# Optimization experiments

Hardware: AMD Instinct MI355X
Metric: run time of the kernel (lower is better)

Reference implementation:

```python
import jax
import jax.numpy as jnp
from jax import lax
import numpy as np

D_MODEL = 4096
BATCH = 4
SEQ = 2048
DEPTH = 2

HEAD_DIM = 128
D_MIX = D_MODEL
D_RG = D_MIX // 4
D_NSA = D_MIX // 2
D_HG = D_MIX - D_RG - D_NSA

RG_BLOCKS = D_RG // HEAD_DIM
RG_CONV = 4
RG_C = 8.0

NSA_HEADS = D_NSA // HEAD_DIM
NSA_KV = 2
NSA_GROUP = NSA_HEADS // NSA_KV
CMP_LEN = 32
CMP_STRIDE = 16
CMP_HIDDEN = 256
SEL_LEN = 64
SEL_TOPN = 16
WINDOW = 512
Q_BLOCK = 64

HG_HEADS = D_HG // HEAD_DIM
HG_CHUNK = 64

ALPHA = (2.0 * DEPTH) ** 0.25
BETA = (8.0 * DEPTH) ** -0.25
ADA_SCALE = 0.1
LN_EPS = 1e-5
RMS_EPS = 1e-6
NEG_INF = -1e30
FORCE_SCORE = 1e9

KV_COLS = 2 * NSA_KV * HEAD_DIM
IN_SIZES = (D_RG, D_RG,
            D_NSA, KV_COLS, KV_COLS, KV_COLS, 3 * NSA_HEADS, D_NSA,
            D_HG, D_HG, D_HG, D_HG)
N_IN = sum(IN_SIZES)


def _layer_norm(x, g, b):
    xf = x.astype(jnp.float32)
    mu = jnp.mean(xf, axis=-1, keepdims=True)
    var = jnp.mean(jnp.square(xf - mu), axis=-1, keepdims=True)
    return ((xf - mu) * lax.rsqrt(var + LN_EPS)).astype(x.dtype) * g + b


def _masked_softmax(logits, valid):
    p = jax.nn.softmax(jnp.where(valid, logits, NEG_INF), axis=-1)
    return p * valid


def _alibi_slopes():
    h = np.arange(1, NSA_HEADS + 1, dtype=np.float32)
    s = np.power(np.float32(2.0), -8.0 * h / NSA_HEADS).astype(np.float32)
    return jnp.asarray(s.reshape(NSA_KV, NSA_GROUP))


def _causal_dwconv(x, w, b):
    T = x.shape[1]
    xp = jnp.pad(x, ((0, 0), (RG_CONV - 1, 0), (0, 0)))
    y = b
    for j in range(RG_CONV):
        y = y + xp[:, j:j + T] * w[j]
    return y


def _rg_lru(x, w_a, b_a, w_x, b_x, lam):
    B, T, _ = x.shape
    xb = x.reshape(B, T, RG_BLOCKS, HEAD_DIM)
    r = jax.nn.sigmoid(jnp.einsum('btnd,nde->btne', xb, w_a).reshape(B, T, D_RG) + b_a)
    i = jax.nn.sigmoid(jnp.einsum('btnd,nde->btne', xb, w_x).reshape(B, T, D_RG) + b_x)
    log_a = (-RG_C * jax.nn.softplus(-lam) * r).astype(jnp.float32)
    a = jnp.exp(log_a)
    mult = jnp.sqrt(-jnp.expm1(2.0 * log_a))
    mult = mult.at[:, 0].set(1.0)
    bx = mult * (i * x).astype(jnp.float32)

    def combine(left, right):
        a_l, b_l = left
        a_r, b_r = right
        return a_l * a_r, a_r * b_l + b_r

    _, h = lax.associative_scan(combine, (a, bx), axis=1)
    return h.astype(x.dtype)


def _nsa(q, kv_c, kv_s, kv_w, gate_logits, pe_k, pe_v, w1_k, w2_k, w1_v, w2_v):
    B, T, _ = q.shape
    dt = q.dtype
    f32 = jnp.float32
    G, R, D = NSA_KV, NSA_GROUP, HEAD_DIM
    scale = D ** -0.5
    slopes = _alibi_slopes()
    qh = q.reshape(B, T, G, R, D)

    def kv_split(kv):
        k, v = jnp.split(kv, 2, axis=-1)
        return k.reshape(B, T, G, D), v.reshape(B, T, G, D)

    kc, vc = kv_split(kv_c)
    ks, vs = kv_split(kv_s)
    kw, vw = kv_split(kv_w)
    t_pos = jnp.arange(T)

    n_cmp = (T - CMP_LEN) // CMP_STRIDE + 1
    cmp_idx = np.arange(n_cmp)[:, None] * CMP_STRIDE + np.arange(CMP_LEN)[None, :]

    def compress(k, pe, w1, w2):
        blk = k[:, cmp_idx] + pe[:, None, :]
        blk = blk.transpose(0, 1, 3, 2, 4).reshape(B, n_cmp, G, CMP_LEN * D)
        return jax.nn.silu(blk @ w1) @ w2

    k_cmp = compress(kc, pe_k, w1_k, w2_k)
    v_cmp = compress(vc, pe_v, w1_v, w2_v)
    cmp_end = jnp.asarray(cmp_idx[:, -1])
    d_cmp = (t_pos[:, None] - cmp_end[None, :]).astype(f32)
    lg_cmp = (jnp.einsum('btgrd,bjgd->bgrtj', qh, k_cmp).astype(f32) * scale
              - slopes[None, :, :, None, None] * d_cmp)
    p_cmp = _masked_softmax(lg_cmp, d_cmp >= 0)
    o_cmp = jnp.einsum('bgrtj,bjgd->btgrd', p_cmp.astype(dt), v_cmp)

    n_sel = T // SEL_LEN
    top_n = min(SEL_TOPN, n_sel)
    s_c = np.arange(n_cmp) * CMP_STRIDE
    s_s = np.arange(n_sel) * SEL_LEN
    overlap = np.clip(np.minimum(s_c[:, None] + CMP_LEN, s_s[None, :] + SEL_LEN)
                      - np.maximum(s_c[:, None], s_s[None, :]), 0, None).astype(np.float32) / CMP_LEN
    imp = jnp.einsum('bgrtj,jn->bgtn', p_cmp, jnp.asarray(overlap))
    n_ids = jnp.arange(n_sel)
    cur = t_pos // SEL_LEN
    future = jnp.asarray(s_s)[None, :] > t_pos[:, None]
    forced = (n_ids[None, :] == 0) | (n_ids[None, :] == cur[:, None]) | (n_ids[None, :] == cur[:, None] - 1)
    imp = jnp.where(future, NEG_INF, jnp.where(forced, FORCE_SCORE, imp))
    _, sel_idx = lax.top_k(imp, top_n)

    n_qb = T // Q_BLOCK
    q_blocks = qh.reshape(B, n_qb, Q_BLOCK, G, R, D).transpose(1, 0, 2, 3, 4, 5)
    idx_blocks = sel_idx.reshape(B, G, n_qb, Q_BLOCK, top_n).transpose(2, 0, 1, 3, 4)
    ks_blk = ks.reshape(B, n_sel, SEL_LEN, G, D).transpose(0, 3, 1, 2, 4)
    vs_blk = vs.reshape(B, n_sel, SEL_LEN, G, D).transpose(0, 3, 1, 2, 4)
    kw_pad = jnp.pad(kw, ((0, 0), (WINDOW, 0), (0, 0), (0, 0)))
    vw_pad = jnp.pad(vw, ((0, 0), (WINDOW, 0), (0, 0), (0, 0)))
    b_ix = jnp.arange(B)[:, None, None, None]
    g_ix = jnp.arange(G)[None, :, None, None]
    n_keys = top_n * SEL_LEN

    def block_fn(args):
        qb, idx, qb_i = args
        q0 = qb_i * Q_BLOCK
        tq = q0 + jnp.arange(Q_BLOCK)
        kg = ks_blk[b_ix, g_ix, idx]
        vg = vs_blk[b_ix, g_ix, idx]
        pos = idx[..., None] * SEL_LEN + jnp.arange(SEL_LEN)
        d_sel = (tq[None, None, :, None, None] - pos).reshape(B, G, 1, Q_BLOCK, n_keys).astype(f32)
        lg = jnp.einsum('bqgrd,bgqnld->bgrqnl', qb, kg).reshape(B, G, R, Q_BLOCK, n_keys).astype(f32) * scale
        p_sel = _masked_softmax(lg - slopes[None, :, :, None, None] * d_sel, d_sel >= 0)
        o_sel = jnp.einsum('bgrqk,bgqkd->bqgrd', p_sel.astype(dt), vg.reshape(B, G, Q_BLOCK, n_keys, D))
        kwin = lax.dynamic_slice_in_dim(kw_pad, q0, WINDOW + Q_BLOCK, axis=1)
        vwin = lax.dynamic_slice_in_dim(vw_pad, q0, WINDOW + Q_BLOCK, axis=1)
        kpos = q0 - WINDOW + jnp.arange(WINDOW + Q_BLOCK)
        d_win = tq[:, None] - kpos[None, :]
        valid = (d_win >= 0) & (d_win < WINDOW) & (kpos[None, :] >= 0)
        lw = (jnp.einsum('bqgrd,bkgd->bgrqk', qb, kwin).astype(f32) * scale
              - slopes[None, :, :, None, None] * d_win.astype(f32))
        p_win = _masked_softmax(lw, valid)
        o_win = jnp.einsum('bgrqk,bkgd->bqgrd', p_win.astype(dt), vwin)
        return o_sel, o_win

    o_sel, o_win = lax.map(block_fn, (q_blocks, idx_blocks, jnp.arange(n_qb)))
    o_sel = o_sel.transpose(1, 0, 2, 3, 4, 5).reshape(B, T, G, R, D)
    o_win = o_win.transpose(1, 0, 2, 3, 4, 5).reshape(B, T, G, R, D)

    g = jax.nn.sigmoid(gate_logits.reshape(B, T, G, R, 3))
    o = g[..., 0:1] * o_cmp + g[..., 1:2] * o_sel + g[..., 2:3] * o_win
    return o.reshape(B, T, D_NSA)


def _hgrn2(q, f_logit, v, out_gate, lb, norm_g):
    B, T, _ = q.shape
    dt = q.dtype
    f32 = jnp.float32
    n_ch = T // HG_CHUNK
    z = f_logit.astype(f32)
    lb = lb.astype(f32)
    log_f = jnp.logaddexp(jnp.log(lb), jnp.log1p(-lb) + jax.nn.log_sigmoid(z))
    k = (1.0 - lb) * jax.nn.sigmoid(-z)
    qs = jax.nn.silu(q.astype(f32))

    def chunks(a):
        return a.reshape(B, n_ch, HG_CHUNK, HG_HEADS, HEAD_DIM).transpose(1, 0, 2, 3, 4)

    qc, kc, vc, lfc = chunks(qs), chunks(k), chunks(v.astype(f32)), chunks(log_f)
    causal = jnp.tril(jnp.ones((HG_CHUNK, HG_CHUNK), dtype=bool))

    def step(S, inp):
        q_, k_, v_, lf = inp
        b = jnp.cumsum(lf, axis=1)
        b_last = b[:, -1]
        o_inter = jnp.einsum('bthk,bhkv->bthv', q_ * jnp.exp(b), S)
        diff = b[:, :, None] - b[:, None, :]
        decay = jnp.exp(jnp.where(causal[None, :, :, None, None], diff, -jnp.inf))
        A = jnp.einsum('bthk,btshk->bhts', q_, decay * k_[:, None])
        o_intra = jnp.einsum('bhts,bshv->bthv', A, v_)
        S = S * jnp.exp(b_last)[..., None] + jnp.einsum('bshk,bshv->bhkv', k_ * jnp.exp(b_last[:, None] - b), v_)
        return S, o_inter + o_intra

    S0 = jnp.zeros((B, HG_HEADS, HEAD_DIM, HEAD_DIM), f32)
    _, o = lax.scan(step, S0, (qc, kc, vc, lfc))
    o = o.transpose(1, 0, 2, 3, 4).reshape(B, T, HG_HEADS, HEAD_DIM)
    o = o * lax.rsqrt(jnp.mean(o * o, axis=-1, keepdims=True) + RMS_EPS) * norm_g.astype(f32)
    return (o.reshape(B, T, D_HG) * jax.nn.silu(out_gate.astype(f32))).astype(dt)


def setup_inputs(seed: int = 0) -> dict:
    key = jax.random.key(seed)
    ks = jax.random.split(key, 24)
    f32 = jnp.float32

    def nrm(k, shape, s):
        return jax.random.normal(k, shape, f32) * s

    a0 = jax.random.uniform(ks[11], (DEPTH, D_RG), f32, 0.9, 0.999) ** (1.0 / RG_C)
    return {
        "x": nrm(ks[0], (BATCH, SEQ, D_MODEL), 1.0),
        "c": nrm(ks[1], (BATCH, D_MODEL), 1.0),
        "w_ada": nrm(ks[2], (DEPTH, D_MODEL, 3 * D_MODEL), ADA_SCALE * D_MODEL ** -0.5),
        "b_ada": nrm(ks[3], (DEPTH, 3 * D_MODEL), 0.02),
        "w_in": nrm(ks[4], (DEPTH, D_MODEL, N_IN), D_MODEL ** -0.5),
        "rg_conv_w": nrm(ks[5], (DEPTH, RG_CONV, D_RG), RG_CONV ** -0.5),
        "rg_conv_b": nrm(ks[6], (DEPTH, D_RG), 0.02),
        "rg_w_a": nrm(ks[7], (DEPTH, RG_BLOCKS, HEAD_DIM, HEAD_DIM), HEAD_DIM ** -0.5),
        "rg_b_a": nrm(ks[8], (DEPTH, D_RG), 0.02),
        "rg_w_x": nrm(ks[9], (DEPTH, RG_BLOCKS, HEAD_DIM, HEAD_DIM), HEAD_DIM ** -0.5),
        "rg_b_x": nrm(ks[10], (DEPTH, D_RG), 0.02),
        "rg_lambda": jnp.log(a0) - jnp.log1p(-a0),
        "nsa_pe_k": nrm(ks[12], (DEPTH, CMP_LEN, HEAD_DIM), 0.1),
        "nsa_pe_v": nrm(ks[13], (DEPTH, CMP_LEN, HEAD_DIM), 0.1),
        "nsa_cmp_w1_k": nrm(ks[14], (DEPTH, CMP_LEN * HEAD_DIM, CMP_HIDDEN), (CMP_LEN * HEAD_DIM) ** -0.5),
# ... rest of the reference not shown
```

## Files before the change

### kernel.hip

```cpp
#include <hip/hip_runtime.h>
#include <cstdio>
#include <cstdint>
#define MK_SPLIT 0
#define PROBE_DUP -1
namespace pg8 {
#define PG8_LAS __attribute__((address_space(3)))
typedef unsigned short bf16_t;
typedef short bf16x8 __attribute__((ext_vector_type(8)));
typedef float f32x4 __attribute__((ext_vector_type(4)));
typedef unsigned u32x4 __attribute__((ext_vector_type(4)));
constexpr int BM = 256, BK = 64, HALF = 128, HTB = HALF * BK * 2  , STAGE_BYTES = 8 * HTB, NXCD = 8, WGM = 8;

__host__ __device__ __forceinline__ int lds_byte(int r, int c) { const int st = (r >> 4) * 2 + (c >> 5), rr = r & 15, cc = c & 31, ob = rr * 64 + cc * 2; return st * 1024 + (ob ^ (((ob >> 9) & 1) << 5)); }
__host__ __device__ __forceinline__ void stage_rc(int b, int& R, int& C) { const int st = b / 1024, sb = b % 1024, swz = sb ^ (((sb >> 9) & 1) << 5); R = (st >> 1) * 16 + swz / 64; C = (st & 1) * 32 + (swz % 64) / 2; }
__host__ __device__ __forceinline__ int perm32(int rho) { const int n = rho >> 4, i = rho & 15; return 8 * (i >> 2) + 4 * n + (i & 3); }

struct Unit { int pm, pn; };
struct Gemm { const bf16_t* A; const bf16_t* Bt; int M, N, K; };

struct StaticOrder {
    int nM, nN, nwg, G, c;
    __host__ __device__ void init(int M, int N, int G_, int c_) { nM = M / BM; nN = N / BM; nwg = nM * nN; G = G_; c = c_; }
    __host__ __device__ bool next(int i, Unit& u) const {
        const long L = (long)i * G + c; if (L >= nwg) return false;
// ... 675 lines not shown
    {
        const int I = F.wave & 1, vt = F.wave >> 1;
        f32x16 o = {};
#pragma unroll
        for (int s = 0; s < 8; ++s) o = mfma32(*(const LAS bf16x8*)(qi + (32 * I + r32) * 136 + 16 * s + 8 * hi), *(const LAS bf16x8*)(sT + (32 * vt + r32) * 136 + 16 * s + 8 * hi), o);
#pragma unroll
        for (int s = 0; s < 4; ++s) if (s < 2 * (I + 1)) o = mfma32(*(const LAS bf16x8*)(Abf + (32 * I + r32) * 72 + 16 * s + 8 * hi), *(const LAS bf16x8*)(vT + (32 * vt + r32) * 72 + 16 * s + 8 * hi), o);
#pragma unroll
        for (int r = 0; r < 16; ++r) { float ss = o[r] * o[r];
            ss += __shfl_xor(ss, 1); ss += __shfl_xor(ss, 2); ss += __shfl_xor(ss, 4); ss += __shfl_xor(ss, 8); ss += __shfl_xor(ss, 16);
            if (r32 == 0) ssq[(32 * I + crow(r, hi)) * 4 + vt] = ss; }
        __syncthreads();
        const int v = 32 * vt + r32; const float ng = F.in[19][l * 128 + v];
        bf16* Y = ws_bf(F, WS_YCAT);
#pragma unroll
        for (int r = 0; r < 16; ++r) { const int t = 32 * I + crow(r, hi);
            const float tot = (ssq[t * 4] + ssq[t * 4 + 1]) + (ssq[t * 4 + 2] + ssq[t * 4 + 3]);
            const float rs = 1.0f / sqrtf(tot * (1.0f / 128.0f) + RMS_EPS);
            const size_t row = (size_t)b * SEQ + 64 * c + t;
            const float gt = silu(bf2f(P[row * NPAD + PC_HGG + h * 128 + v]));
            Y[row * DM + 3072 + h * 128 + v] = (bf16)f2bf(o[r] * rs * ng * gt); }
    }
    __syncthreads();
}

__device__ __forceinline__ void cmp_item(Frame& F, int l, int item) {
    const int kv = item >> 6, rt = item & 63;
    const int arow = F.lane & 15, kq = F.lane >> 4;
    LAS float* slots = (LAS float*)F.lds;
    LAS bf16* hbf = (LAS bf16*)(F.lds + 65536);
    const bf16* P = ws_bf(F, WS_P);
    int rho = rt * 16 + arow; if (rho > 1015) rho = 1015;
    const int b = rho / 254, rem = rho - b * 254, j = rem >> 1, g = rem & 1;
    const bf16* xrow = P + ((size_t)b * SEQ + 16 * j) * NPAD + PC_KVC + kv * 256 + g * 128;
    const bf16* W1T = ws_bf(F, WS_W1T) + (size_t)(l * 2 + kv) * 256 * 4096;
    const float* pe = (kv ? F.in[13] : F.in[12]) + l * 32 * 128;
    f32x4 acc[16];
#pragma unroll
    for (int n = 0; n < 16; ++n) acc[n] = (f32x4){0.f, 0.f, 0.f, 0.f};
    for (int li = 0; li < 4; ++li) { const int lidx = 4 * F.wave + li;
#pragma unroll
        for (int ds = 0; ds < 4; ++ds) { const int d = 32 * ds + 8 * kq;
            const v4u xa = *(const GAS v4u*)(xrow + (size_t)lidx * NPAD + d);
            const f32x4 p0 = *(const GAS f32x4*)(pe + lidx * 128 + d), p1 = *(const GAS f32x4*)(pe + lidx * 128 + d + 4);
            v4u aw; aw.x = pk2(bflo(xa.x) + p0[0], bfhi(xa.x) + p0[1]); aw.y = pk2(bflo(xa.y) + p0[2], bfhi(xa.y) + p0[3]);
            aw.z = pk2(bflo(xa.z) + p1[0], bfhi(xa.z) + p1[1]); aw.w = pk2(bflo(xa.w) + p1[2], bfhi(xa.w) + p1[3]);
            const bf16x8 a = as_bf16x8(aw); const int kbase = lidx * 128 + d;
#pragma unroll
            for (int n = 0; n < 16; ++n) { const bf16x8 bb = *(const GAS bf16x8*)(W1T + (size_t)(16 * n + arow) * 4096 + kbase); acc[n] = mfma16(a, bb, acc[n]); }
        } }
    if (F.wave >= 4) {
#pragma unroll
        for (int n = 0; n < 16; ++n)
#pragma unroll
            for (int rg = 0; rg < 4; ++rg) slots[((F.wave - 4) * 16 + 4 * kq + rg) * 256 + 16 * n + arow] = acc[n][rg]; }
    __syncthreads();
    if (F.wave < 4) {
#pragma unroll
        for (int n = 0; n < 16; ++n)
#pragma unroll
            for (int rg = 0; rg < 4; ++rg) slots[(F.wave * 16 + 4 * kq + rg) * 256 + 16 * n + arow] += acc[n][rg]; }
    __syncthreads();
#pragma unroll
    for (int e = 0; e < 8; ++e) { const int idx = F.tid * 8 + e; const float s = (slots[idx] + slots[4096 + idx]) + (slots[8192 + idx] + slots[12288 + idx]);
        hbf[(idx >> 8) * 264 + (idx & 255)] = (bf16)f2bf(silu(s)); }
    __syncthreads();
    {
        const bf16* W2T = ws_bf(F, WS_W2T) + (size_t)(l * 2 + kv) * 128 * 256;
        f32x4 a2 = {0.f, 0.f, 0.f, 0.f};
#pragma unroll
        for (int ks = 0; ks < 8; ++ks) { const bf16x8 a = *(const LAS bf16x8*)(hbf + arow * 264 + 32 * ks + 8 * kq);
            const bf16x8 bb = *(const GAS bf16x8*)(W2T + (size_t)(16 * F.wave + arow) * 256 + 32 * ks + 8 * kq); a2 = mfma16(a, bb, a2); }
        bf16* CMP = ws_bf(F, kv ? WS_VCMP : WS_KCMP);
#pragma unroll
        for (int rg = 0; rg < 4; ++rg) { const int rho2 = rt * 16 + 4 * kq + rg;
            if (rho2 < 1016) { const int b2 = rho2 / 254, rem2 = rho2 - b2 * 254, j2 = rem2 >> 1, g2 = rem2 & 1;
                CMP[((size_t)(b2 * 2 + g2) * 128 + j2) * 128 + 16 * F.wave + arow] = (bf16)f2bf(a2[rg]); } }
    }
    __syncthreads();
}

#define KSWZ(row, colB) ((row) * 256 + ((colB) ^ (((row) & 7) << 4)))
__device__ __forceinline__ int v_st(int k, int c) { const int kk = (k & ~0xC) | ((k & 4) << 1) | ((k & 8) >> 1); return ((kk >> 3) * 4 + (c >> 5)) * 512 + ((kk & 7) * 32 + (c & 31)) * 2; }
__device__ __forceinline__ int v_rd_base(int lane) { return ((lane & 3) << 3) | (((lane >> 2) & 3) << 6) | (((lane >> 4) & 1) << 5) | (((lane >> 5) & 1) << 8); }
constexpr int v_rd_off(int d0, int ks, int half) { return d0 * 512 + ks * 4096 + half * 2048; }
template <int OFF> __device__ __forceinline__ s16x4 tr_read(int vb) {
    s16x4 r; asm volatile("ds_read_b64_tr_b16 %0, %1 offset:%2" : "=&v"(r) : "v"(vb), "i"(OFF) : "memory"); return r;
}
template <int D0> __device__ __forceinline__ void pv_one(f32x16& od, int vb, bf16x8 pa0, bf16x8 pa1, bf16x8 pa2, bf16x8 pa3) {
    const s16x4 l0 = tr_read<v_rd_off(D0, 0, 0)>(vb), h0 = tr_read<v_rd_off(D0, 0, 1)>(vb), l1 = tr_read<v_rd_off(D0, 1, 0)>(vb), h1 = tr_read<v_rd_off(D0, 1, 1)>(vb);
    const s16x4 l2 = tr_read<v_rd_off(D0, 2, 0)>(vb), h2 = tr_read<v_rd_off(D0, 2, 1)>(vb), l3 = tr_read<v_rd_off(D0, 3, 0)>(vb), h3 = tr_read<v_rd_off(D0, 3, 1)>(vb);
    asm volatile("s_waitcnt lgkmcnt(0)" ::: "memory"); SBAR();
#define PK(L, H) (bf16x8){L[0], L[1], L[2], L[3], H[0], H[1], H[2], H[3]}
    od = mfma32(pa0, PK(l0, h0), od);
    od = mfma32(pa1, PK(l1, h1), od);
    od = mfma32(pa2, PK(l2, h2), od);
    od = mfma32(pa3, PK(l3, h3), od);
#undef PK
}
__device__ __forceinline__ void pv_d0(f32x16* o, int vb, bf16x8 pa0, bf16x8 pa1, bf16x8 pa2, bf16x8 pa3) {
    pv_one<0>(o[0], vb, pa0, pa1, pa2, pa3); pv_one<1>(o[1], vb, pa0, pa1, pa2, pa3); pv_one<2>(o[2], vb, pa0, pa1, pa2, pa3); pv_one<3>(o[3], vb, pa0, pa1, pa2, pa3);
}
__device__ __forceinline__ void qkt(f32x16& p0, f32x16& p1, const LAS char* Ks, const bf16x8* qr, int r32, int hi) {
    p0 = f32x16{}; p1 = f32x16{};
#pragma unroll
    for (int d0 = 0; d0 < 8; ++d0) { const int cb = (d0 * 16 + hi * 8) * 2;
        const bf16x8 b0 = *(const LAS bf16x8*)(Ks + KSWZ(r32, cb));
        const bf16x8 b1 = *(const LAS bf16x8*)(Ks + KSWZ(32 + r32, cb));
        p0 = mfma32(b0, qr[d0], p0);
        p1 = mfma32(b1, qr[d0], p1); }
}
__device__ __forceinline__ void p_to_frag(const f32x16& p0, const f32x16& p1, bf16x8& pa0, bf16x8& pa1, bf16x8& pa2, bf16x8& pa3) {
#define PK4(P, BASE, OUT) do { unsigned a0 = cvtpk(P[BASE + 0], P[BASE + 1]), a1 = cvtpk(P[BASE + 2], P[BASE + 3]);   \
    unsigned b0 = cvtpk(P[BASE + 4], P[BASE + 5]), b1 = cvtpk(P[BASE + 6], P[BASE + 7]);                              \
    auto r0 = __builtin_amdgcn_permlane32_swap(a0, b0, false, false); auto r1 = __builtin_amdgcn_permlane32_swap(a1, b1, false, false); \
    v4u w = {r0[0], r1[0], r0[1], r1[1]}; OUT = as_bf16x8(w); } while (0)
    PK4(p0, 0, pa0); PK4(p0, 8, pa1); PK4(p1, 0, pa2); PK4(p1, 8, pa3);
#undef PK4
}
__device__ __forceinline__ float half_swap_max(float v) { auto rr = __builtin_amdgcn_permlane32_swap(__float_as_uint(v), __float_as_uint(v), false, false); return fmaxf(__uint_as_float(rr[0]), __uint_as_float(rr[1])); }
__device__ __forceinline__ float half_swap_sum(float v) { auto rr = __builtin_amdgcn_permlane32_swap(__float_as_uint(v), __float_as_uint(v), false, false); return __uint_as_float(rr[0]) + __uint_as_float(rr[1]); }

struct KVRegs { v4u k0, k1, v0, v1; };
__device__ __forceinline__ void kv_load(KVRegs& R, const bf16* Kg, const bf16* Vg, size_t ld, int sr, int sc) {
    R.k0 = *(const GAS v4u*)(Kg + (size_t)sr * ld + sc); R.k1 = *(const GAS v4u*)(Kg + (size_t)(32 + sr) * ld + sc);
    R.v0 = *(const GAS v4u*)(Vg + (size_t)sr * ld + sc); R.v1 = *(const GAS v4u*)(Vg + (size_t)(32 + sr) * ld + sc);
}
__device__ __forceinline__ void kv_write(const KVRegs& R, LAS char* Kl, LAS char* Vl, int sr, int sc) {
    *(LAS v4u*)(Kl + KSWZ(sr, sc * 2)) = R.k0; *(LAS v4u*)(Kl + KSWZ(32 + sr, sc * 2)) = R.k1;
    *(LAS v4u*)(Vl + v_st(sr, sc)) = R.v0; *(LAS v4u*)(Vl + v_st(32 + sr, sc)) = R.v1;
}
constexpr int koff(int r) { return (r & 3) + 8 * (r >> 2); }
template <int MODE>
__device__ __forceinline__ void sm_tile(f32x16& p0, f32x16& p1, int dist0, bool rowsel, float C1, float C2, float& m, float& l, float& alpha) {
    float pmax = -1e30f;
#pragma unroll
    for (int r = 0; r < 16; ++r) { const int d = dist0 - koff(r); const bool ok = (MODE == 0) ? (rowsel && d >= 0) : (d >= 0 && d < WINDOW);
        const float lg = ok ? fmaf(p0[r], C1, -C2 * (float)d) : -1e30f; p0[r] = lg; pmax = fmaxf(pmax, lg); }
#pragma unroll
    for (int r = 0; r < 16; ++r) { const int d = dist0 - 32 - koff(r); const bool ok = (MODE == 0) ? (rowsel && d >= 0) : (d >= 0 && d < WINDOW);
        const float lg = ok ? fmaf(p1[r], C1, -C2 * (float)d) : -1e30f; p1[r] = lg; pmax = fmaxf(pmax, lg); }
    pmax = half_swap_max(pmax);
    const float mn = fmaxf(m, pmax);
    alpha = __builtin_amdgcn_exp2f(m - mn);
    const float mref = (mn < -1e29f) ? 0.f : mn;
    float ps = 0.f;
#pragma unroll
    for (int r = 0; r < 16; ++r) { p0[r] = __builtin_amdgcn_exp2f(p0[r] - mref); ps += p0[r]; }
#pragma unroll
    for (int r = 0; r < 16; ++r) { p1[r] = __builtin_amdgcn_exp2f(p1[r] - mref); ps += p1[r]; }
    ps = half_swap_sum(ps);
    l = l * alpha + ps; m = mn;
}
__device__ __forceinline__ void sm_tile_fast(f32x16& p0, f32x16& p1, float base, float C1, float C2, float& m, float& l, float& alpha) {
    float pmax = -1e30f;
#pragma unroll
    for (int r = 0; r < 16; ++r) { const float lg = fmaf(p0[r], C1, fmaf((float)koff(r), C2, base)); p0[r] = lg; pmax = fmaxf(pmax, lg); }
#pragma unroll
    for (int r = 0; r < 16; ++r) { const float lg = fmaf(p1[r], C1, fmaf((float)(koff(r) + 32), C2, base)); p1[r] = lg; pmax = fmaxf(pmax, lg); }
    pmax = half_swap_max(pmax);
    const float mn = fmaxf(m, pmax);
    alpha = __builtin_amdgcn_exp2f(m - mn);
    const float mref = (mn < -1e29f) ? 0.f : mn;
    float ps = 0.f;
#pragma unroll
    for (int r = 0; r < 16; ++r) { p0[r] = __builtin_amdgcn_exp2f(p0[r] - mref); ps += p0[r]; }
#pragma unroll
    for (int r = 0; r < 16; ++r) { p1[r] = __builtin_amdgcn_exp2f(p1[r] - mref); ps += p1[r]; }
    ps = half_swap_sum(ps);
    l = l * alpha + ps; m = mn;
}
__device__ __forceinline__ void o_rescale(f32x16* o, float a, LAS float* al_l, int r32, int hi) {
    if (__any(a < 1.0f)) { if (hi == 0) al_l[r32] = a; LDS_WAIT();
#pragma unroll
        for (int r = 0; r < 16; ++r) { const float s = al_l[crow(r, hi)];
#pragma unroll
            for (int d = 0; d < 4; ++d) o[d][r] *= s; }
        LDS_WAIT(); }
}
__device__ __forceinline__ void row_bcast16(float v, float* out16, LAS float* li_l, int r32, int hi) {
    if (hi == 0) li_l[r32] = v; LDS_WAIT();
#pragma unroll
    for (int r = 0; r < 16; ++r) out16[r] = li_l[crow(r, hi)];
    LDS_WAIT();
}

__device__ __forceinline__ void nsa_cmp_item(Frame& F, int l, int item) {
    const int qb = item & 31, g = (item >> 5) & 1, b = item >> 6, q0 = 64 * qb;
    const int ntile = (4 * qb + 3) > 64 ? 2 : 1;
    LAS char* Kl = (LAS char*)F.lds; LAS char* Vl = Kl + 32768;
    LAS float* wsf = (LAS float*)(F.lds + 65536) + F.wave * 64;
    LAS float* impP = (LAS float*)(F.lds + 67584);
    const bf16* P = ws_bf(F, WS_P);
    const int r32 = F.lane & 31, hi = F.lane >> 5;
    {   const int sr = F.tid >> 4, sc = (F.tid & 15) * 8;
        const bf16* KC = ws_bf(F, WS_KCMP) + (size_t)(b * 2 + g) * 128 * 128; const bf16* VC = ws_bf(F, WS_VCMP) + (size_t)(b * 2 + g) * 128 * 128;
        for (int tl = 0; tl < ntile; ++tl) { KVRegs R; kv_load(R, KC + tl * 64 * 128, VC + tl * 64 * 128, 128, sr, sc); kv_write(R, Kl + tl * 16384, Vl + tl * 16384, sr, sc); } }
    __syncthreads();
    const int hg = g * 8 + F.wave;
    const float slope = exp2f(-0.5f * (float)(hg + 1));
    const int vb0 = (int)(uintptr_t)Vl + v_rd_base(F.lane);
    float* OACC = ws_f(F, WS_OACC);
    for (int qh = 0; qh < 2; ++qh) {
        const int t = q0 + 32 * qh + r32; const size_t row = (size_t)b * SEQ + t;
        bf16x8 qr[8];
#pragma unroll
        for (int d0 = 0; d0 < 8; ++d0) qr[d0] = *(const GAS bf16x8*)(P + row * NPAD + PC_Q + hg * 128 + 16 * d0 + 8 * hi);
        f32x16 p0, p1, p2, p3;
        qkt(p0, p1, Kl, qr, r32, hi);
        if (ntile == 2) qkt(p2, p3, Kl + 16384, qr, r32, hi); else { p2 = f32x16{}; p3 = f32x16{}; }
        const int base0 = t - 31 - 64 * hi; float mx = -1e30f;
#define LG(Pv, SH) _Pragma("unroll") for (int r = 0; r < 16; ++r) { const int d = base0 - (SH) - 16 * koff(r); const float lg = (d >= 0) ? (Pv[r] * SM_SCALE - slope * (float)d) : -1e30f; Pv[r] = lg; mx = fmaxf(mx, lg); }
        LG(p0, 0) LG(p1, 512) LG(p2, 1024) LG(p3, 1536)
#undef LG
        mx = half_swap_max(mx);
        const float mref = (mx < -1e29f) ? 0.f : mx; float sum = 0.f;
#define EX(Pv) _Pragma("unroll") for (int r = 0; r < 16; ++r) { Pv[r] = __expf(Pv[r] - mref); sum += Pv[r]; }
        EX(p0) EX(p1) EX(p2) EX(p3)
#undef EX
        sum = half_swap_sum(sum);
        const float inv = sum > 0.f ? 1.0f / sum : 0.f;
#define SC(Pv, S) _Pragma("unroll") for (int r = 0; r < 16; ++r) Pv[r] *= (S);
        SC(p0, inv) SC(p1, inv) SC(p2, inv) SC(p3, inv)
        {   float cg[16], sp[16];
#define GRP(Pv, GB) _Pragma("unroll") for (int i = 0; i < 4; ++i) { sp[(GB) + i] = 0.5f * Pv[4 * i + 3]; cg[(GB) + i] = (Pv[4 * i] + Pv[4 * i + 1]) + (Pv[4 * i + 2] + sp[(GB) + i]); }
            GRP(p0, 0) GRP(p1, 4) GRP(p2, 8) GRP(p3, 12)
#undef GRP
            float oth[16];
#pragma unroll
            for (int G = 0; G < 16; ++G) oth[G] = __shfl_xor(sp[G], 32);
#pragma unroll
            for (int G = 0; G < 16; ++G) { float v = cg[G]; if (hi) v += oth[G]; else if (G > 0) v += oth[G - 1];
                impP[(F.wave * 64 + 32 * qh + r32) * 32 + 2 * G + hi] = v; }
        }
        const float g0 = sigm(bf2f(P[row * NPAD + PC_GL + hg * 3 + 0]));
        SC(p0, g0) SC(p1, g0) SC(p2, g0) SC(p3, g0)
#undef SC
        f32x16 o[4] = {};
        { bf16x8 pa0, pa1, pa2, pa3; p_to_frag(p0, p1, pa0, pa1, pa2, pa3); pv_d0(o, vb0, pa0, pa1, pa2, pa3); }
        if (ntile == 2) { bf16x8 pa0, pa1, pa2, pa3; p_to_frag(p2, p3, pa0, pa1, pa2, pa3); pv_d0(o, vb0 + 16384, pa0, pa1, pa2, pa3); }
#pragma unroll
        for (int r = 0; r < 16; ++r) { const size_t orow = (size_t)b * SEQ + q0 + 32 * qh + crow(r, hi);
#pragma unroll
            for (int d0 = 0; d0 < 4; ++d0) OACC[orow * D_NSA + hg * 128 + 32 * d0 + r32] = o[d0][r]; }
    }
    __syncthreads();
    LAS float* impS = (LAS float*)F.lds;
    const int q = F.tid >> 3, sub = F.tid & 7;
#pragma unroll
    for (int e = 0; e < 4; ++e) { const int n = 4 * sub + e; float s = 0.f;
#pragma unroll
        for (int w = 0; w < 8; ++w) s += impP[(w * 64 + q) * 32 + n];
        if (n > qb) s = -1e30f; else if (n == 0 || n == qb || n == qb - 1) s = 1e9f;
        impS[q * 33 + n] = s; }
    __syncthreads();
    {   float mine[4]; int rank[4];
#pragma unroll
        for (int e = 0; e < 4; ++e) { mine[e] = impS[q * 33 + 4 * sub + e]; rank[e] = 0; }
        for (int mI = 0; mI < 32; ++mI) { const float sm = impS[q * 33 + mI];
#pragma unroll
            for (int e = 0; e < 4; ++e) rank[e] += (sm > mine[e] || (sm == mine[e] && mI < 4 * sub + e)) ? 1 : 0; }
        unsigned bits = 0u;
#pragma unroll
        for (int e = 0; e < 4; ++e) if (rank[e] < TOPN && (4 * sub + e) <= qb) bits |= 1u << (4 * sub + e);
        bits |= __shfl_xor(bits, 1); bits |= __shfl_xor(bits, 2); bits |= __shfl_xor(bits, 4);
        if (sub == 0) ((unsigned*)(F.ws + WS_SEL))[(size_t)(b * 2 + g) * SEQ + q0 + q] = bits;
    }
    __syncthreads();
}

template <int MODE>
__device__ __forceinline__ void attn_branch(Frame& F, f32x16* o, float& lsum, const bf16x8* qr, const bf16* Kg, const bf16* Vg, unsigned tiles, unsigned mymask,
                                            int t, int qb, float C1, float C2, LAS char* KV, LAS float* wsf) {
    const int r32 = F.lane & 31, hi = F.lane >> 5, sr = F.tid >> 4, sc = (F.tid & 15) * 8;
    float m = -1e30f; lsum = 0.f;
    unsigned rem = tiles; int cur = 0;
    KVRegs R;
    { const int n = 31 - __builtin_clz(rem); kv_load(R, Kg + (size_t)(64 * n) * NPAD, Vg + (size_t)(64 * n) * NPAD, NPAD, sr, sc); }
    __syncthreads();
    kv_write(R, KV, KV + 16384, sr, sc);
    __syncthreads();
    while (rem) {
        const int n = 31 - __builtin_clz(rem); rem &= ~(1u << n);
        LAS char* Kl = KV + cur * 32768; LAS char* Vl = Kl + 16384;
        if (rem) { const int n2 = 31 - __builtin_clz(rem); kv_load(R, Kg + (size_t)(64 * n2) * NPAD, Vg + (size_t)(64 * n2) * NPAD, NPAD, sr, sc); }
        f32x16 p0, p1; qkt(p0, p1, Kl, qr, r32, hi);
        float alpha;
        int dist0 = t - 64 * n - 4 * hi; asm volatile("" : "+v"(dist0));
        const bool rowsel = ((mymask >> n) & 1u) != 0u;
        const bool masked = (n == qb) || (MODE == 1 && n == qb - 8);
        if (masked) sm_tile<MODE>(p0, p1, dist0, rowsel, C1, C2, m, lsum, alpha);
        else sm_tile_fast(p0, p1, rowsel ? -C2 * (float)dist0 : -1e30f, C1, C2, m, lsum, alpha);
        o_rescale(o, alpha, wsf, r32, hi);
        bf16x8 pa0, pa1, pa2, pa3; p_to_frag(p0, p1, pa0, pa1, pa2, pa3);
        pv_d0(o, (int)(uintptr_t)Vl + v_rd_base(F.lane), pa0, pa1, pa2, pa3);
        if (rem) kv_write(R, KV + (cur ^ 1) * 32768, KV + (cur ^ 1) * 32768 + 16384, sr, sc);
        __syncthreads();
        cur ^= 1;
    }
}
__device__ __forceinline__ void nsa_attn_item(Frame& F, int l, int item) {
    const int qb = 31 - (item >> 4), rest = item & 15, b = rest >> 2, g = (rest >> 1) & 1, hh = rest & 1, q0 = 64 * qb;
    const int r32 = F.lane & 31, hi = F.lane >> 5;
    const int hg = 8 * g + 4 * hh + (F.wave >> 1), qh = F.wave & 1, t = q0 + 32 * qh + r32;
    const size_t row = (size_t)b * SEQ + t;
    const float slope = exp2f(-0.5f * (float)(hg + 1)), C1 = SM_SCALE * LOG2E, C2 = slope * LOG2E;
    LAS char* KV = (LAS char*)F.lds; LAS float* wsf = (LAS float*)(F.lds + 65536) + F.wave * 64;
    const bf16* P = ws_bf(F, WS_P);
    bf16x8 qr[8];
#pragma unroll
    for (int d0 = 0; d0 < 8; ++d0) qr[d0] = *(const GAS bf16x8*)(P + row * NPAD + PC_Q + hg * 128 + 16 * d0 + 8 * hi);
    const unsigned* SEL = (const unsigned*)(F.ws + WS_SEL) + (size_t)(b * 2 + g) * SEQ;
    const unsigned mymask = SEL[t];
    unsigned uni = SEL[q0 + F.lane];
#pragma unroll
    for (int o_ = 1; o_ < 64; o_ <<= 1) uni |= __shfl_xor(uni, o_);
    uni = __builtin_amdgcn_readfirstlane(uni);
    const unsigned upto = (qb == 31) ? 0xffffffffu : ((2u << qb) - 1u);
    const float* OACC = ws_f(F, WS_OACC);
    LAS unsigned* stash = (LAS unsigned*)(F.lds + 67584) + F.tid;
    float lsum, rs[16];
    {
        f32x16 o[4] = {};
        attn_branch<0>(F, o, lsum, qr, P + (size_t)b * SEQ * NPAD + PC_KVS + g * 128, P + (size_t)b * SEQ * NPAD + PC_KVS + 256 + g * 128, uni & upto, mymask, t, qb, C1, C2, KV, wsf);
        const float g1 = sigm(bf2f(P[row * NPAD + PC_GL + hg * 3 + 1]));
        row_bcast16(g1 / lsum, rs, wsf + 32, r32, hi);
#pragma unroll
        for (int d0 = 0; d0 < 4; ++d0)
#pragma unroll
            for (int r = 0; r < 16; r += 2) stash[(d0 * 8 + (r >> 1)) * 512] = cvtpk(o[d0][r] * rs[r], o[d0][r + 1] * rs[r + 1]);
    }
    {
        f32x16 o[4] = {};
        const int nlo = qb > 8 ? qb - 8 : 0;
        const unsigned wt = upto & ~((1u << nlo) - 1u);
        attn_branch<1>(F, o, lsum, qr, P + (size_t)b * SEQ * NPAD + PC_KVW + g * 128, P + (size_t)b * SEQ * NPAD + PC_KVW + 256 + g * 128, wt, 0xffffffffu, t, qb, C1, C2, KV, wsf);
        const float g2 = sigm(bf2f(P[row * NPAD + PC_GL + hg * 3 + 2]));
        row_bcast16(g2 / lsum, rs, wsf + 32, r32, hi);
        const size_t rb = (size_t)b * SEQ + q0 + 32 * qh + 4 * hi;
        const float* oa = OACC + rb * D_NSA + hg * 128 + r32;
        const bf16* gp = P + rb * NPAD + PC_NSAG + hg * 128 + r32;
        bf16* yp = ws_bf(F, WS_YCAT) + rb * DM + 1024 + hg * 128 + r32;
#pragma unroll
        for (int r = 0; r < 16; ++r) {
#pragma unroll
            for (int d0 = 0; d0 < 4; ++d0) { const unsigned sw = stash[(d0 * 8 + (r >> 1)) * 512];
                const float sel = (r & 1) ? bfhi(sw) : bflo(sw);
                const float v = oa[(size_t)koff(r) * D_NSA + 32 * d0] + sel + o[d0][r] * rs[r];
                const float gt = silu(bf2f(gp[(size_t)koff(r) * NPAD + 32 * d0]));
                yp[(size_t)koff(r) * DM + 32 * d0] = (bf16)f2bf(v * gt); }
            asm volatile("" ::: "memory");
        }
    }
    __syncthreads();
}

#ifndef PROBE_DUP
#define PROBE_DUP -1
#endif
#ifndef MK_SPLIT
#define MK_SPLIT 0
#endif
constexpr int N_PHASES = 2 + 6 * DEPTH;
struct Args { const float* in[23]; float* out; unsigned char* ws; int ph_lo, ph_hi; };
__global__ void __launch_bounds__(NWAVES * 64, 2) hymba_fwd(Args args) {
    extern __shared__ __attribute__((aligned(16))) unsigned char lds[];
    Frame F;
    F.lds = (LAS unsigned char*)lds;
    F.MISC = (volatile LAS unsigned*)(F.lds + MISC_OFF);
    F.tid = threadIdx.x; F.lane = F.tid & 63; F.wave = __builtin_amdgcn_readfirstlane(F.tid >> 6);
    F.G = gridDim.x; { const int bx = blockIdx.x; F.vcu = (F.G % 8 == 0) ? (bx % 8) * (F.G / 8) + bx / 8 : bx; }
    F.ws = args.ws; F.out = args.out; F.ctl = (gu32*)(args.ws + WS_CTL);
    F.in = args.in;
    for (int u = F.tid; u < (LDS_BYTES - LDSCTL_OFF) / 4; u += NWAVES * 64) ((LAS unsigned*)(F.lds + LDSCTL_OFF))[u] = 0u;
    __syncthreads();
#if MK_SPLIT
#define GRID_BAR() do { } while (0)
#else
    XcdBarrier bar = xcd_barrier_post((unsigned*)(F.ctl + CW_BAR), F.MISC + 8);
#define GRID_BAR() xcd_barrier(bar)
#endif
#if MK_SPLIT
    const int lo = args.ph_lo, hi_ = args.ph_hi;
#define IN(k) (lo <= (k) && (k) < hi_)
#define BOTH(k) (IN(k) && IN((k) + 1))
#else
#define IN(k) true
#define BOTH(k) ((k) + 1 < N_PHASES)
#endif

    if (IN(0)) { launder(F); p0_prologue(F);
#if PROBE_DUP == 0
            launder(F); __syncthreads(); p0_prologue(F);
#endif
        if (BOTH(0)) GRID_BAR(); }
    if (IN(1)) { launder(F); p1_u0(F); if (BOTH(1)) GRID_BAR(); }
    for (int l = 0; l < DEPTH; ++l) {
        const int pb = 2 + 6 * l;
        if (IN(pb + 0)) { launder(F);
            pg8::Gemm g{ws_bf(F, WS_U), ws_bf(F, WS_WIN) + (size_t)l * NPAD * DM, MROWS, NPAD, DM}; pg8::StaticOrder S; S.init(MROWS, NPAD, F.G, (int)blockIdx.x);
            pg8::EpiBf16 E{ws_bf(F, WS_P), NPAD};
            pg8::gemm_phase<pg8::EpiBf16, pg8::StaticOrder, true, true>(F.lds, g, S, E);
#if PROBE_DUP == 1
            launder(F); __syncthreads(); pg8::gemm_phase<pg8::EpiBf16, pg8::StaticOrder, true, true>(F.lds, g, S, E);
#endif
            if (BOTH(pb + 0)) GRID_BAR();
        }
        if (IN(pb + 1)) { launder(F);
            for (int it = F.vcu; it < 128; it += F.G) cmp_item(F, l, it);
            launder(F);
            for (int it = F.vcu; it < 1024; it += F.G) hg1_item(F, l, it);
            launder(F);
            for (int it = F.vcu; it < 1024; it += F.G) rg_item<1>(F, l, it);
#if PROBE_DUP == 2
            launder(F); for (int it = F.vcu; it < 128; it += F.G) cmp_item(F, l, it); launder(F); for (int it = F.vcu; it < 1024; it += F.G) hg1_item(F, l, it); launder(F); for (int it = F.vcu; it < 1024; it += F.G) rg_item<1>(F, l, it);
#endif
            if (BOTH(pb + 1)) GRID_BAR();
        }
        if (IN(pb + 2)) { launder(F);
            for (int it = F.vcu; it < 256; it += F.G) nsa_cmp_item(F, l, it);
#if PROBE_DUP == 3
            launder(F); for (int it = F.vcu; it < 256; it += F.G) nsa_cmp_item(F, l, it);
#endif
            launder(F);
            hg_pass2(F);
            launder(F);
            rg_pass2(F);
            if (BOTH(pb + 2)) GRID_BAR();
        }
        if (IN(pb + 3)) { launder(F);
            for (;;) { const int it = q_next(F, l * 4 + 0); if (it >= 512) break; nsa_attn_item(F, l, it); }
#if PROBE_DUP == 4
            launder(F); for (;;) { const int it = q_next(F, 8 + l * 4 + 0); if (it >= 512) break; nsa_attn_item(F, l, it); }
#endif
            launder(F);
            for (;;) { const int it = q_next(F, l * 4 + 1); if (it >= 1024) break; hg3_item(F, l, it); }
            launder(F);
            for (;;) { const int it = q_next(F, l * 4 + 2); if (it >= 1024) break; rg_item<3>(F, l, it); }
#if PROBE_DUP == 5
            launder(F); for (;;) { const int it = q_next(F, 8 + l * 4 + 1); if (it >= 1024) break; hg3_item(F, l, it); } launder(F); for (;;) { const int it = q_next(F, 8 + l * 4 + 2); if (it >= 1024) break; rg_item<3>(F, l, it); }
#endif
            if (BOTH(pb + 3)) GRID_BAR();
        }
        if (IN(pb + 4)) { launder(F);
            pg8::Gemm g{ws_bf(F, WS_YCAT), ws_bf(F, WS_WOUT) + (size_t)l * DM * DM, MROWS, DM, DM}; pg8::StaticOrder S; S.init(MROWS, DM, F.G, (int)blockIdx.x);
            pg8::EpiResid E{l == 0 ? F.in[0] : ws_f(F, WS_XRES), ws_f(F, WS_V), ws_f(F, WS_MOD) + (size_t)l * 4 * 12288 + 2 * DM, 12288, SEQ, DM, ALPHA};
            pg8::gemm_phase<pg8::EpiResid, pg8::StaticOrder, true, true>(F.lds, g, S, E);
#if PROBE_DUP == 6
            launder(F); __syncthreads(); pg8::gemm_phase<pg8::EpiResid, pg8::StaticOrder, true, true>(F.lds, g, S, E);
#endif
            if (BOTH(pb + 4)) GRID_BAR();
        }
        if (IN(pb + 5)) { launder(F);
            ln_phase(F, l, (l == DEPTH - 1) ? F.out : ws_f(F, WS_XRES), l != DEPTH - 1);
#if PROBE_DUP == 7
            launder(F); ln_phase(F, l, (l == DEPTH - 1) ? F.out : ws_f(F, WS_XRES), l != DEPTH - 1);
#endif
            if (BOTH(pb + 5)) GRID_BAR();
        }
    }
#undef IN
#undef BOTH
}

extern "C" void kernel_launch(void* const* d_in, const int* in_sizes, int n_in, void* d_out, int out_size, void* d_ws, size_t ws_size, hipStream_t stream) {
    static int grid = 0;
    if (grid == 0) {
        if (n_in != 23 || in_sizes[0] != MROWS * DM || out_size != MROWS * DM || ws_size < WS_END) {
            fprintf(stderr, "kernel_launch: shape/workspace mismatch: n_in %d in0 %d out %d ws %zu (need %zu)\n", n_in, n_in > 0 ? in_sizes[0] : -1, out_size, ws_size, (size_t)WS_END); grid = -1; return; }
        int dev = 0, cus = 0, per_cu = 0;
        if (hipGetDevice(&dev) != hipSuccess || hipDeviceGetAttribute(&cus, hipDeviceAttributeMultiprocessorCount, dev) != hipSuccess) { fprintf(stderr, "kernel_launch: device query failed\n"); grid = -1; return; }
        if (hipFuncSetAttribute((const void*)hymba_fwd, hipFuncAttributeMaxDynamicSharedMemorySize, LDS_BYTES) != hipSuccess) { fprintf(stderr, "kernel_launch: hipFuncSetAttribute failed\n"); grid = -1; return; }
        if (hipOccupancyMaxActiveBlocksPerMultiprocessor(&per_cu, (const void*)hymba_fwd, NWAVES * 64, LDS_BYTES) != hipSuccess || per_cu < 1)
            fprintf(stderr, "kernel_launch: note: occupancy query reports %d workgroups per CU\n", per_cu);
        (void)hipGetLastError();
        grid = cus;
    }
    if (grid < 0) return;
    if (hipMemsetAsync((char*)d_ws + WS_CTL, 0, CTL_ZERO_BYTES, stream) != hipSuccess) { fprintf(stderr, "kernel_launch: memset failed\n"); return; }
    Args a{};
    for (int i = 0; i < 23; ++i) a.in[i] = (const float*)d_in[i];
    a.out = (float*)d_out; a.ws = (unsigned char*)d_ws;
#if MK_SPLIT
    for (int ph = 0; ph < N_PHASES; ++ph) { a.ph_lo = ph; a.ph_hi = ph + 1;
        hipLaunchKernelGGL(hymba_fwd, dim3(grid), dim3(NWAVES * 64), LDS_BYTES, stream, a); }
#else
    a.ph_lo = 0; a.ph_hi = N_PHASES;
    hipLaunchKernelGGL(hymba_fwd, dim3(grid), dim3(NWAVES * 64), LDS_BYTES, stream, a);
#endif
    const hipError_t le = hipPeekAtLastError();
    if (le != hipSuccess) fprintf(stderr, "kernel_launch: launch failed: %s\n", hipGetErrorName(le));
}
```

Measured before the change: 3.758 ms.

## Fuse compressed-branch PV into NSA attention kernel and stage KV via async LDS loads

```diff
diff --git a/kernel.hip b/kernel.hip
--- a/kernel.hip
+++ b/kernel.hip
@@ -851,6 +851,24 @@
     ps = half_swap_sum(ps);
     l = l * alpha + ps; m = mn;
 }
+__device__ __forceinline__ void sm_tile_cmp(f32x16& p0, f32x16& p1, int dist0, float C1, float C2, float& m, float& l, float& alpha) {
+    float pmax = -1e30f;
+#pragma unroll
+    for (int r = 0; r < 16; ++r) { const int d = dist0 - 16 * koff(r); const float lg = (d >= 0) ? fmaf(p0[r], C1, -C2 * (float)d) : -1e30f; p0[r] = lg; pmax = fmaxf(pmax, lg); }
+#pragma unroll
+    for (int r = 0; r < 16; ++r) { const int d = dist0 - 512 - 16 * koff(r); const float lg = (d >= 0) ? fmaf(p1[r], C1, -C2 * (float)d) : -1e30f; p1[r] = lg; pmax = fmaxf(pmax, lg); }
+    pmax = half_swap_max(pmax);
+    const float mn = fmaxf(m, pmax);
+    alpha = __builtin_amdgcn_exp2f(m - mn);
+    const float mref = (mn < -1e29f) ? 0.f : mn;
+    float ps = 0.f;
+#pragma unroll
+    for (int r = 0; r < 16; ++r) { p0[r] = __builtin_amdgcn_exp2f(p0[r] - mref); ps += p0[r]; }
+#pragma unroll
+    for (int r = 0; r < 16; ++r) { p1[r] = __builtin_amdgcn_exp2f(p1[r] - mref); ps += p1[r]; }
+    ps = half_swap_sum(ps);
+    l = l * alpha + ps; m = mn;
+}
 __device__ __forceinline__ void sm_tile_fast(f32x16& p0, f32x16& p1, float base, float C1, float C2, float& m, float& l, float& alpha) {
     float pmax = -1e30f;
 #pragma unroll
@@ -887,19 +905,17 @@
 __device__ __forceinline__ void nsa_cmp_item(Frame& F, int l, int item) {
     const int qb = item & 31, g = (item >> 5) & 1, b = item >> 6, q0 = 64 * qb;
     const int ntile = (4 * qb + 3) > 64 ? 2 : 1;
-    LAS char* Kl = (LAS char*)F.lds; LAS char* Vl = Kl + 32768;
-    LAS float* wsf = (LAS float*)(F.lds + 65536) + F.wave * 64;
+    LAS char* Kl = (LAS char*)F.lds;
     LAS float* impP = (LAS float*)(F.lds + 67584);
     const bf16* P = ws_bf(F, WS_P);
     const int r32 = F.lane & 31, hi = F.lane >> 5;
     {   const int sr = F.tid >> 4, sc = (F.tid & 15) * 8;
-        const bf16* KC = ws_bf(F, WS_KCMP) + (size_t)(b * 2 + g) * 128 * 128; const bf16* VC = ws_bf(F, WS_VCMP) + (size_t)(b * 2 + g) * 128 * 128;
-        for (int tl = 0; tl < ntile; ++tl) { KVRegs R; kv_load(R, KC + tl * 64 * 128, VC + tl * 64 * 128, 128, sr, sc); kv_write(R, Kl + tl * 16384, Vl + tl * 16384, sr, sc); } }
+        const bf16* KC = ws_bf(F, WS_KCMP) + (size_t)(b * 2 + g) * 128 * 128;
+        for (int tl = 0; tl < ntile; ++tl) { const v4u k0 = *(const GAS v4u*)(KC + (size_t)(tl * 64 + sr) * 128 + sc), k1 = *(const GAS v4u*)(KC + (size_t)(tl * 64 + 32 + sr) * 128 + sc);
+            *(LAS v4u*)(Kl + tl * 16384 + KSWZ(sr, sc * 2)) = k0; *(LAS v4u*)(Kl + tl * 16384 + KSWZ(32 + sr, sc * 2)) = k1; } }
     __syncthreads();
     const int hg = g * 8 + F.wave;
     const float slope = exp2f(-0.5f * (float)(hg + 1));
-    const int vb0 = (int)(uintptr_t)Vl + v_rd_base(F.lane);
-    float* OACC = ws_f(F, WS_OACC);
     for (int qh = 0; qh < 2; ++qh) {
         const int t = q0 + 32 * qh + r32; const size_t row = (size_t)b * SEQ + t;
         bf16x8 qr[8];
@@ -932,16 +948,7 @@
             for (int G = 0; G < 16; ++G) { float v = cg[G]; if (hi) v += oth[G]; else if (G > 0) v += oth[G - 1];
                 impP[(F.wave * 64 + 32 * qh + r32) * 32 + 2 * G + hi] = v; }
         }
-        const float g0 = sigm(bf2f(P[row * NPAD + PC_GL + hg * 3 + 0]));
-        SC(p0, g0) SC(p1, g0) SC(p2, g0) SC(p3, g0)
 #undef SC
-        f32x16 o[4] = {};
-        { bf16x8 pa0, pa1, pa2, pa3; p_to_frag(p0, p1, pa0, pa1, pa2, pa3); pv_d0(o, vb0, pa0, pa1, pa2, pa3); }
-        if (ntile == 2) { bf16x8 pa0, pa1, pa2, pa3; p_to_frag(p2, p3, pa0, pa1, pa2, pa3); pv_d0(o, vb0 + 16384, pa0, pa1, pa2, pa3); }
-#pragma unroll
-        for (int r = 0; r < 16; ++r) { const size_t orow = (size_t)b * SEQ + q0 + 32 * qh + crow(r, hi);
-#pragma unroll
-            for (int d0 = 0; d0 < 4; ++d0) OACC[orow * D_NSA + hg * 128 + 32 * d0 + r32] = o[d0][r]; }
     }
     __syncthreads();
     LAS float* impS = (LAS float*)F.lds;
@@ -968,33 +975,45 @@
     __syncthreads();
 }
 
-template <int MODE>
-__device__ __forceinline__ void attn_branch(Frame& F, f32x16* o, float& lsum, const bf16x8* qr, const bf16* Kg, const bf16* Vg, unsigned tiles, unsigned mymask,
-                                            int t, int qb, float C1, float C2, LAS char* KV, LAS float* wsf) {
-    const int r32 = F.lane & 31, hi = F.lane >> 5, sr = F.tid >> 4, sc = (F.tid & 15) * 8;
+__device__ __forceinline__ void kv_src_offsets(int tid, size_t ld, unsigned (&ko)[2], unsigned (&vo)[2]) {
+#pragma unroll
+    for (int p = 0; p < 2; ++p) { const int L = p * 8192 + tid * 16;
+        const int row = L >> 8, cB = (L & 255) ^ ((row & 7) << 4); ko[p] = (unsigned)(row * ld + (cB >> 1));
+        const int sub = L >> 9, within = (L & 511) >> 1, kk = (sub >> 2) * 8 + (within >> 5), c = (sub & 3) * 32 + (within & 31);
+        const int k = (kk & ~0xC) | ((kk & 4) << 1) | ((kk & 8) >> 1); vo[p] = (unsigned)(k * ld + c); }
+}
+__device__ __forceinline__ void kv_stage(const bf16* Kt, const bf16* Vt, const unsigned (&ko)[2], const unsigned (&vo)[2], LAS char* slot, int wave) {
+#pragma unroll
+    for (int p = 0; p < 2; ++p) __builtin_amdgcn_global_load_lds((const unsigned*)(Kt + ko[p]), (LAS unsigned*)(slot + p * 8192 + wave * 1024), 16, 0, 0);
+#pragma unroll
+    for (int p = 0; p < 2; ++p) __builtin_amdgcn_global_load_lds((const unsigned*)(Vt + vo[p]), (LAS unsigned*)(slot + 16384 + p * 8192 + wave * 1024), 16, 0, 0);
+}
+__device__ __forceinline__ void attn_branch(const int MODE, Frame& F, f32x16* o, float& lsum, const bf16x8* qr, const bf16* Kg, const bf16* Vg, unsigned tiles, unsigned mymask,
+                                            int t, int qb, float C1, float C2, LAS char* KV, LAS float* wsf, size_t ld) {
+    const int r32 = F.lane & 31, hi = F.lane >> 5;
     float m = -1e30f; lsum = 0.f;
     unsigned rem = tiles; int cur = 0;
-    KVRegs R;
-    { const int n = 31 - __builtin_clz(rem); kv_load(R, Kg + (size_t)(64 * n) * NPAD, Vg + (size_t)(64 * n) * NPAD, NPAD, sr, sc); }
-    __syncthreads();
-    kv_write(R, KV, KV + 16384, sr, sc);
-    __syncthreads();
+    unsigned ko[2], vo[2]; kv_src_offsets(F.tid, ld, ko, vo);
+    { const int n = 31 - __builtin_clz(rem); kv_stage(Kg + (size_t)(64 * n) * ld, Vg + (size_t)(64 * n) * ld, ko, vo, KV, F.wave); }
+    VM_WAIT(); __syncthreads();
     while (rem) {
         const int n = 31 - __builtin_clz(rem); rem &= ~(1u << n);
         LAS char* Kl = KV + cur * 32768; LAS char* Vl = Kl + 16384;
-        if (rem) { const int n2 = 31 - __builtin_clz(rem); kv_load(R, Kg + (size_t)(64 * n2) * NPAD, Vg + (size_t)(64 * n2) * NPAD, NPAD, sr, sc); }
+        if (rem) { const int n2 = 31 - __builtin_clz(rem); kv_stage(Kg + (size_t)(64 * n2) * ld, Vg + (size_t)(64 * n2) * ld, ko, vo, KV + (cur ^ 1) * 32768, F.wave); }
         f32x16 p0, p1; qkt(p0, p1, Kl, qr, r32, hi);
         float alpha;
-        int dist0 = t - 64 * n - 4 * hi; asm volatile("" : "+v"(dist0));
-        const bool rowsel = ((mymask >> n) & 1u) != 0u;
-        const bool masked = (n == qb) || (MODE == 1 && n == qb - 8);
-        if (masked) sm_tile<MODE>(p0, p1, dist0, rowsel, C1, C2, m, lsum, alpha);
-        else sm_tile_fast(p0, p1, rowsel ? -C2 * (float)dist0 : -1e30f, C1, C2, m, lsum, alpha);
+        if (MODE == 2) { int dist0 = t - 31 - 1024 * n - 64 * hi; asm volatile("" : "+v"(dist0)); sm_tile_cmp(p0, p1, dist0, C1, C2, m, lsum, alpha); }
+        else {
+            int dist0 = t - 64 * n - 4 * hi; asm volatile("" : "+v"(dist0));
+            const bool rowsel = ((mymask >> n) & 1u) != 0u;
+            const bool masked = (n == qb) || (MODE == 1 && n == qb - 8);
+            if (masked) { if (MODE == 1) sm_tile<1>(p0, p1, dist0, rowsel, C1, C2, m, lsum, alpha); else sm_tile<0>(p0, p1, dist0, rowsel, C1, C2, m, lsum, alpha); }
+            else sm_tile_fast(p0, p1, rowsel ? -C2 * (float)dist0 : -1e30f, C1, C2, m, lsum, alpha);
+        }
         o_rescale(o, alpha, wsf, r32, hi);
         bf16x8 pa0, pa1, pa2, pa3; p_to_frag(p0, p1, pa0, pa1, pa2, pa3);
         pv_d0(o, (int)(uintptr_t)Vl + v_rd_base(F.lane), pa0, pa1, pa2, pa3);
-        if (rem) kv_write(R, KV + (cur ^ 1) * 32768, KV + (cur ^ 1) * 32768 + 16384, sr, sc);
-        __syncthreads();
+        VM_WAIT(); __syncthreads();
         cur ^= 1;
     }
 }
@@ -1004,7 +1023,7 @@
     const int hg = 8 * g + 4 * hh + (F.wave >> 1), qh = F.wave & 1, t = q0 + 32 * qh + r32;
     const size_t row = (size_t)b * SEQ + t;
     const float slope = exp2f(-0.5f * (float)(hg + 1)), C1 = SM_SCALE * LOG2E, C2 = slope * LOG2E;
-    LAS char* KV = (LAS char*)F.lds; LAS float* wsf = (LAS float*)(F.lds + 65536) + F.wave * 64;
+    LAS char* KV = (LAS char*)F.lds; LAS float* wsf = (LAS float*)(F.lds + 69632) + F.wave * 64;
     const bf16* P = ws_bf(F, WS_P);
     bf16x8 qr[8];
 #pragma unroll
@@ -1016,39 +1035,49 @@
     for (int o_ = 1; o_ < 64; o_ <<= 1) uni |= __shfl_xor(uni, o_);
     uni = __builtin_amdgcn_readfirstlane(uni);
     const unsigned upto = (qb == 31) ? 0xffffffffu : ((2u << qb) - 1u);
-    const float* OACC = ws_f(F, WS_OACC);
-    LAS unsigned* stash = (LAS unsigned*)(F.lds + 67584) + F.tid;
-    float lsum, rs[16];
-    {
+    LAS unsigned* stash = (LAS unsigned*)(F.lds + 71680) + F.tid;
+    const int nlo = qb > 8 ? qb - 8 : 0;
+#pragma unroll
+    for (int br = 0; br < 3; ++br) {
+        const int mode = (br == 0) ? 2 : (br == 1 ? 0 : 1);
+        const bf16* Kg = (br == 0) ? ws_bf(F, WS_KCMP) + (size_t)(b * 2 + g) * 128 * 128 : P + (size_t)b * SEQ * NPAD + (br == 1 ? PC_KVS : PC_KVW) + g * 128;
+        const bf16* Vg = (br == 0) ? ws_bf(F, WS_VCMP) + (size_t)(b * 2 + g) * 128 * 128 : Kg + 256;
+        const size_t ld = (br == 0) ? 128 : NPAD;
+        const unsigned tiles = (br == 0) ? ((4 * qb + 3) > 64 ? 3u : 1u) : (br == 1 ? (uni & upto) : (upto & ~((1u << nlo) - 1u)));
         f32x16 o[4] = {};
-        attn_branch<0>(F, o, lsum, qr, P + (size_t)b * SEQ * NPAD + PC_KVS + g * 128, P + (size_t)b * SEQ * NPAD + PC_KVS + 256 + g * 128, uni & upto, mymask, t, qb, C1, C2, KV, wsf);
-        const float g1 = sigm(bf2f(P[row * NPAD + PC_GL + hg * 3 + 1]));
-        row_bcast16(g1 / lsum, rs, wsf + 32, r32, hi);
-#pragma unroll
-        for (int d0 = 0; d0 < 4; ++d0)
-#pragma unroll
-            for (int r = 0; r < 16; r += 2) stash[(d0 * 8 + (r >> 1)) * 512] = cvtpk(o[d0][r] * rs[r], o[d0][r + 1] * rs[r + 1]);
-    }
-    {
-        f32x16 o[4] = {};
-        const int nlo = qb > 8 ? qb - 8 : 0;
-        const unsigned wt = upto & ~((1u << nlo) - 1u);
-        attn_branch<1>(F, o, lsum, qr, P + (size_t)b * SEQ * NPAD + PC_KVW + g * 128, P + (size_t)b * SEQ * NPAD + PC_KVW + 256 + g * 128, wt, 0xffffffffu, t, qb, C1, C2, KV, wsf);
-        const float g2 = sigm(bf2f(P[row * NPAD + PC_GL + hg * 3 + 2]));
-        row_bcast16(g2 / lsum, rs, wsf + 32, r32, hi);
-        const size_t rb = (size_t)b * SEQ + q0 + 32 * qh + 4 * hi;
-        const float* oa = OACC + rb * D_NSA + hg * 128 + r32;
-        const bf16* gp = P + rb * NPAD + PC_NSAG + hg * 128 + r32;
-        bf16* yp = ws_bf(F, WS_YCAT) + rb * DM + 1024 + hg * 128 + r32;
-#pragma unroll
-        for (int r = 0; r < 16; ++r) {
-#pragma unroll
-            for (int d0 = 0; d0 < 4; ++d0) { const unsigned sw = stash[(d0 * 8 + (r >> 1)) * 512];
-                const float sel = (r & 1) ? bfhi(sw) : bflo(sw);
-                const float v = oa[(size_t)koff(r) * D_NSA + 32 * d0] + sel + o[d0][r] * rs[r];
-                const float gt = silu(bf2f(gp[(size_t)koff(r) * NPAD + 32 * d0]));
-                yp[(size_t)koff(r) * DM + 32 * d0] = (bf16)f2bf(v * gt); }
-            asm volatile("" ::: "memory");
+        float lsum, rs[16];
+        attn_branch(mode, F, o, lsum, qr, Kg, Vg, tiles, (br == 1) ? mymask : 0xffffffffu, t, qb, C1, C2, KV, wsf, ld);
+        const float gt = sigm(bf2f(P[row * NPAD + PC_GL + hg * 3 + br]));
+        row_bcast16(lsum > 0.f ? gt / lsum : 0.f, rs, wsf + 32, r32, hi);
+        if (br == 0) {
+#pragma unroll
+            for (int d0 = 0; d0 < 4; ++d0)
+#pragma unroll
+                for (int r = 0; r < 16; r += 2) stash[(d0 * 8 + (r >> 1)) * 512] = cvtpk(o[d0][r] * rs[r], o[d0][r + 1] * rs[r + 1]);
+        } else if (br == 1) {
+#pragma unroll
+            for (int d0 = 0; d0 < 4; ++d0)
+#pragma unroll
+                for (int r = 0; r < 16; r += 2) { const unsigned sw = stash[(d0 * 8 + (r >> 1)) * 512];
+                    stash[(d0 * 8 + (r >> 1)) * 512] = cvtpk(bflo(sw) + o[d0][r] * rs[r], bfhi(sw) + o[d0][r + 1] * rs[r + 1]); }
+        } else {
+            LAS bf16* Yl = (LAS bf16*)(F.lds + F.wave * 8704);
+#pragma unroll
+            for (int d0 = 0; d0 < 4; ++d0)
+#pragma unroll
+                for (int r = 0; r < 16; ++r) { const unsigned sw = stash[(d0 * 8 + (r >> 1)) * 512];
+                    const float v = ((r & 1) ? bfhi(sw) : bflo(sw)) + o[d0][r] * rs[r];
+                    Yl[(koff(r) + 4 * hi) * 136 + 32 * d0 + r32] = (bf16)f2bf(v); }
+            LDS_WAIT(); asm volatile("" ::: "memory");
+            const int yr = F.lane >> 1, yh = (F.lane & 1) * 64;
+            const size_t orow = (size_t)b * SEQ + q0 + 32 * qh + yr;
+            const bf16* gp = P + orow * NPAD + PC_NSAG + hg * 128 + yh;
+            bf16* yp = ws_bf(F, WS_YCAT) + orow * DM + 1024 + hg * 128 + yh;
+#pragma unroll
+            for (int i2 = 0; i2 < 8; ++i2) { const v4u w = *(const LAS v4u*)(Yl + yr * 136 + yh + 8 * i2); const v4u gq = *(const GAS v4u*)(gp + 8 * i2);
+                v4u y; y.x = pk2(bflo(w.x) * silu(bflo(gq.x)), bfhi(w.x) * silu(bfhi(gq.x))); y.y = pk2(bflo(w.y) * silu(bflo(gq.y)), bfhi(w.y) * silu(bfhi(gq.y)));
+                y.z = pk2(bflo(w.z) * silu(bflo(gq.z)), bfhi(w.z) * silu(bfhi(gq.z))); y.w = pk2(bflo(w.w) * silu(bflo(gq.w)), bfhi(w.w) * silu(bfhi(gq.w)));
+                *(GAS v4u*)(yp + 8 * i2) = y; }
         }
     }
     __syncthreads();
```

New measurement: 3.614 ms. -3.8%, faster.
